# Optimization experiments

Hardware: AMD Instinct MI355X
Metric: run time of the kernel (lower is better)

## Reference

```python
"""One layer of a hybrid autoregressive decoder trunk with Hymba-style parallel head groups.

Inputs:
  x  (BATCH, SEQ, D_MODEL) float32 residual stream
  c  (BATCH, D_MODEL) float32 per-sequence conditioning vector
  plus per-layer parameters stacked on a leading DEPTH axis.
Output: (BATCH, SEQ, D_MODEL).

Per layer:
  mix sub-layer: RMSNorm -> adaLN shift/scale -> ONE input projection whose columns are
    split into [q | k | v] for 8 dilated sliding-window attention heads (LongNet mixture of
    dilations (128,1),(512,4),(2048,16), QK-norm, ALiBi, causal) and [u] for 64 S5 channel
    groups (16 channels each, 64-dim complex diagonal state, ZOH, associative scan) + GLU;
    each branch RMS-normalised, concatenated, ONE output projection, adaLN gate, residual.
  channel sub-layer: RMSNorm -> adaLN shift/scale -> squared-ReLU MLP -> adaLN gate, residual.
"""
import math
import jax, jax.numpy as jnp
from jax import lax

D_MODEL = 2048
BATCH = 4
SEQ = 8192
DEPTH = 1

MIX_WIDTH = D_MODEL
ATTN_WIDTH = D_MODEL // 2
HEAD_DIM = 128
N_HEADS = ATTN_WIDTH // HEAD_DIM
DILATION_PATTERNS = ((128, 1), (512, 4), (2048, 16))
SSM_WIDTH = MIX_WIDTH - ATTN_WIDTH
SSM_GROUP = 16
N_SSM_GROUPS = SSM_WIDTH // SSM_GROUP
STATE_DIM = 64
SSM_CHUNK = 128
IN_WIDTH = 3 * ATTN_WIDTH + SSM_WIDTH
D_FF = 4 * D_MODEL
N_MOD = 6
EPS = 1e-6
DT_MIN = 1e-3
DT_MAX = 1e-1


def rms_norm(x, g):
    xf = x.astype(jnp.float32)
    y = xf * lax.rsqrt(jnp.mean(xf * xf, axis=-1, keepdims=True) + EPS) * g.astype(jnp.float32)
    return y.astype(x.dtype)


def alibi_slopes(n_heads):
    return 2.0 ** (-8.0 * (jnp.arange(n_heads, dtype=jnp.float32) + 1.0) / n_heads)


def dilated_pattern(q, k, v, slopes, window, dilation):
    """Causal attention of each query to positions t, t-d, t-2d, ..., t-window.
    q,k,v: (B,S,H,E) float32. Returns normalised output (B,S,H,E) and log-sum-exp (B,S,H).
    Keys are gathered by stride: position t = i*d + r lives in residue stream r at index i,
    so the pattern becomes a width-(window/d) causal band in each residue stream."""
    b, s, h, e = q.shape
    n = window // dilation
    L = s // dilation
    nb = -(-L // n)
    Lp = nb * n

    def to_blocks(t):
        t = t.reshape(b, L, dilation, h, e)
        t = jnp.pad(t, ((0, 0), (0, Lp - L), (0, 0), (0, 0), (0, 0)))
        return t.reshape(b, nb, n, dilation, h, e)

    def with_prev(t):
        prev = jnp.pad(t, ((0, 0), (1, 0), (0, 0), (0, 0), (0, 0), (0, 0)))[:, :-1]
        return jnp.concatenate([prev, t], axis=2)

    qb = to_blocks(q)
    kw = with_prev(to_blocks(k))
    vw = with_prev(to_blocks(v))
    scores = jnp.einsum('bnqrhe,bnkrhe->bnrhqk', qb, kw) * (HEAD_DIM ** -0.5)

    qi = jnp.arange(n)[:, None]
    ki = jnp.arange(2 * n)[None, :]
    steps = qi - ki + n
    key_idx = jnp.arange(nb)[:, None, None] * n - n + ki
    valid = (steps >= 0) & (steps <= n) & (key_idx >= 0)
    bias = -slopes[:, None, None] * (steps * dilation).astype(jnp.float32)
    scores = scores + bias[None, None, None]
    scores = jnp.where(valid[None, :, None, None], scores, -jnp.inf)

    m = jnp.max(scores, axis=-1, keepdims=True)
    p = jnp.exp(scores - m)
    denom = jnp.sum(p, axis=-1, keepdims=True)
    out = jnp.einsum('bnrhqk,bnkrhe->bnqrhe', p, vw)
    denom_q = jnp.moveaxis(denom[..., 0], -1, 2)
    lse_q = jnp.moveaxis(m[..., 0], -1, 2) + jnp.log(denom_q)
    out = out / denom_q[..., None]
    out = out.reshape(b, Lp, dilation, h, e)[:, :L].reshape(b, s, h, e)
    lse = lse_q.reshape(b, Lp, dilation, h)[:, :L].reshape(b, s, h)
    return out, lse


def dilated_attention(q, k, v):
    """LongNet mixture of dilations: per-pattern outputs weighted by their softmax denominators."""
    slopes = alibi_slopes(N_HEADS)
    outs, lses = [], []
    for window, dilation in DILATION_PATTERNS:
        o, l = dilated_pattern(q, k, v, slopes, window, dilation)
        outs.append(o)
        lses.append(l)
    w = jax.nn.softmax(jnp.stack(lses, axis=0), axis=0)
    return jnp.sum(w[..., None] * jnp.stack(outs, axis=0), axis=0)


def _ssm_combine(e_i, e_j):
    a_i, b_i = e_i
    a_j, b_j = e_j
    return a_j * a_i, a_j * b_i + b_j


def s5_mixer(u, lam_re, lam_im, log_step, b_re, b_im, c_re, c_im, d_skip):
    """S5 diagonal complex SSM, one 64-dim state per group of 16 channels (MIMO).
    u: (B,S,SSM_WIDTH). Returns Re(C h) + D u, shape (B,S,SSM_WIDTH) float32."""
    bsz, s, _ = u.shape
    uf = u.astype(jnp.float32).reshape(bsz, s, N_SSM_GROUPS, SSM_GROUP)
    lam = lax.complex(lam_re.astype(jnp.float32), lam_im.astype(jnp.float32))
    step = jnp.exp(log_step.astype(jnp.float32))[:, None]
    a_bar = jnp.exp(lam * step)
    b_mat = lax.complex(b_re.astype(jnp.float32), b_im.astype(jnp.float32))
    b_bar = ((a_bar - 1.0) / lam)[..., None] * b_mat
    c_mat = lax.complex(c_re.astype(jnp.float32), c_im.astype(jnp.float32))
    n_chunks = s // SSM_CHUNK
    u_chunks = uf.reshape(bsz, n_chunks, SSM_CHUNK, N_SSM_GROUPS, SSM_GROUP).transpose(1, 0, 2, 3, 4)
    a_full = jnp.broadcast_to(a_bar, (bsz, SSM_CHUNK, N_SSM_GROUPS, STATE_DIM))

    def segment(h, u_c):
        bu = jnp.einsum('blgi,gpi->blgp', u_c.astype(jnp.complex64), b_bar)
        bu = bu.at[:, 0].add(a_bar * h)
        _, hs = lax.associative_scan(_ssm_combine, (a_full, bu), axis=1)
        y = jnp.real(jnp.einsum('blgp,gip->blgi', hs, c_mat))
        return hs[:, -1], y

    h0 = jnp.zeros((bsz, N_SSM_GROUPS, STATE_DIM), jnp.complex64)
    _, ys = lax.scan(segment, h0, u_chunks)
    y = ys.transpose(1, 0, 2, 3, 4).reshape(bsz, s, N_SSM_GROUPS, SSM_GROUP)
    y = y + d_skip.astype(jnp.float32).reshape(N_SSM_GROUPS, SSM_GROUP) * uf
    return y.reshape(bsz, s, SSM_WIDTH)


def hybrid_layer(x, c, w_ada, b_ada, norm1_g, w_in, q_norm_g, k_norm_g, lam_re, lam_im,
                 log_step, b_re, b_im, c_re, c_im, d_skip, w_glu, b_glu, attn_out_g,
                 ssm_out_g, w_out, norm2_g, w_ff1, w_ff2):
    bsz, s, _ = x.shape
    mod = (jax.nn.silu(c) @ w_ada + b_ada)[:, None, :]
    sh1, sc1, g1, sh2, sc2, g2 = jnp.split(mod, N_MOD, axis=-1)

    h = rms_norm(x, norm1_g) * (1.0 + sc1) + sh1
    proj = h @ w_in
    q, k, v, u = jnp.split(proj, [ATTN_WIDTH, 2 * ATTN_WIDTH, 3 * ATTN_WIDTH], axis=-1)
    q = rms_norm(q.reshape(bsz, s, N_HEADS, HEAD_DIM), q_norm_g).astype(jnp.float32)
    k = rms_norm(k.reshape(bsz, s, N_HEADS, HEAD_DIM), k_norm_g).astype(jnp.float32)
    v = v.reshape(bsz, s, N_HEADS, HEAD_DIM).astype(jnp.float32)
    attn = dilated_attention(q, k, v).reshape(bsz, s, ATTN_WIDTH).astype(x.dtype)

    y = jax.nn.gelu(s5_mixer(u, lam_re, lam_im, log_step, b_re, b_im, c_re, c_im, d_skip)).astype(x.dtype)
    ssm = y * jax.nn.sigmoid(y @ w_glu + b_glu)

    mixed = jnp.concatenate([rms_norm(attn, attn_out_g), rms_norm(ssm, ssm_out_g)], axis=-1) @ w_out
    x = x + g1 * mixed

    h2 = rms_norm(x, norm2_g) * (1.0 + sc2) + sh2
    ff = jnp.square(jax.nn.relu(h2 @ w_ff1)) @ w_ff2
    return x + g2 * ff


def setup_inputs(seed: int = 0) -> dict:
    key = jax.random.key(seed)
    ks = jax.random.split(key, 26)
    f32 = jnp.float32
    nrm = lambda k, shape, scale: jax.random.normal(k, shape, f32) * scale
    G, P = N_SSM_GROUPS, STATE_DIM
    lam_im_base = jnp.pi * jnp.arange(P, dtype=f32)
    return {
        "x": nrm(ks[0], (BATCH, SEQ, D_MODEL), 1.0),
        "c": nrm(ks[1], (BATCH, D_MODEL), 1.0),
        "w_ada": nrm(ks[2], (DEPTH, D_MODEL, N_MOD * D_MODEL), 0.5 * D_MODEL ** -0.5),
        "b_ada": nrm(ks[3], (DEPTH, N_MOD * D_MODEL), 0.01),
        "norm1_g": 1.0 + nrm(ks[4], (DEPTH, D_MODEL), 0.01),
        "w_in": nrm(ks[5], (DEPTH, D_MODEL, IN_WIDTH), D_MODEL ** -0.5),
        "q_norm_g": 1.0 + nrm(ks[6], (DEPTH, HEAD_DIM), 0.01),
        "k_norm_g": 1.0 + nrm(ks[7], (DEPTH, HEAD_DIM), 0.01),
        "lam_re": -0.5 + nrm(ks[8], (DEPTH, G, P), 0.01),
        "lam_im": lam_im_base + nrm(ks[9], (DEPTH, G, P), 0.01),
        "log_step": jax.random.uniform(ks[10], (DEPTH, G), f32, math.log(DT_MIN), math.log(DT_MAX)),
        "b_re": nrm(ks[11], (DEPTH, G, P, SSM_GROUP), (2.0 * SSM_GROUP) ** -0.5),
        "b_im": nrm(ks[12], (DEPTH, G, P, SSM_GROUP), (2.0 * SSM_GROUP) ** -0.5),
        "c_re": nrm(ks[13], (DEPTH, G, SSM_GROUP, P), (2.0 * P) ** -0.5),
        "c_im": nrm(ks[14], (DEPTH, G, SSM_GROUP, P), (2.0 * P) ** -0.5),
        "d_skip": nrm(ks[15], (DEPTH, SSM_WIDTH), 1.0),
        "w_glu": nrm(ks[16], (DEPTH, SSM_WIDTH, SSM_WIDTH), SSM_WIDTH ** -0.5),
        "b_glu": nrm(ks[17], (DEPTH, SSM_WIDTH), 0.01),
        "attn_out_g": 1.0 + nrm(ks[18], (DEPTH, ATTN_WIDTH), 0.01),
        "ssm_out_g": 1.0 + nrm(ks[19], (DEPTH, SSM_WIDTH), 0.01),
        "w_out": nrm(ks[20], (DEPTH, MIX_WIDTH, D_MODEL), MIX_WIDTH ** -0.5),
        "norm2_g": 1.0 + nrm(ks[21], (DEPTH, D_MODEL), 0.01),
        "w_ff1": nrm(ks[22], (DEPTH, D_MODEL, D_FF), D_MODEL ** -0.5),
        "w_ff2": nrm(ks[23], (DEPTH, D_FF, D_MODEL), D_FF ** -0.5),
    }


def reference(x, c, w_ada, b_ada, norm1_g, w_in, q_norm_g, k_norm_g, lam_re, lam_im, log_step,
              b_re, b_im, c_re, c_im, d_skip, w_glu, b_glu, attn_out_g, ssm_out_g, w_out,
              norm2_g, w_ff1, w_ff2):
    for l in range(DEPTH):
        x = hybrid_layer(x, c, w_ada[l], b_ada[l], norm1_g[l], w_in[l], q_norm_g[l], k_norm_g[l],
                         lam_re[l], lam_im[l], log_step[l], b_re[l], b_im[l], c_re[l], c_im[l],
                         d_skip[l], w_glu[l], b_glu[l], attn_out_g[l], ssm_out_g[l], w_out[l],
                         norm2_g[l], w_ff1[l], w_ff2[l])
    return x
```

## Files before the change

### kernel.hip

```cpp
#include <hip/hip_runtime.h>
#include <hip/hip_cooperative_groups.h>
#include <cstdio>
#include <cstdint>
namespace cg = cooperative_groups;

#ifndef PH_MASK
#define PH_MASK 0xFFF
#endif
#ifndef DUP_MASK
#define DUP_MASK 0
#endif
#define NREP(k) ((((DUP_MASK) >> (k)) & 1) ? 2 : 1)
#ifndef ONE_LAUNCH
#define ONE_LAUNCH 1
#endif

#define LAS __attribute__((address_space(3)))
typedef unsigned short bf16_t;
typedef short bf16x8 __attribute__((ext_vector_type(8)));
typedef short s16x4 __attribute__((ext_vector_type(4)));
typedef float f32x4 __attribute__((ext_vector_type(4)));
typedef float f32x2 __attribute__((ext_vector_type(2)));
typedef unsigned u32x4 __attribute__((ext_vector_type(4)));
typedef unsigned u32x2 __attribute__((ext_vector_type(2)));
typedef __bf16 bf16x2_t __attribute__((ext_vector_type(2)));

constexpr int DM = 2048, BATCH = 4, SEQ = 8192, MTOK = BATCH * SEQ;
constexpr int AW = 1024, HD = 128, NH = 8, SW = 1024, NG = 64, GS = 16, NP = 64;
constexpr int INW = 4096, DFF = 8192, NMODC = 6 * DM;
constexpr int LS = 32;
constexpr int NSC = SEQ / LS;
constexpr int RPG = BATCH * NSC;
constexpr int KU = GS * LS;
constexpr int KA = KU + 128;
constexpr int NT = GS * LS;
constexpr int MSSM = NG * RPG;
constexpr float EPS = 1e-6f;
constexpr float QSCALE = 0.08838834764831845f * 1.4426950408889634f;

constexpr size_t MiB = 1u << 20;
constexpr size_t WS_CTL = 0, CTL_BYTES = 1 * MiB;
constexpr size_t WS_MODP = 1 * MiB;
constexpr size_t WS_MOD = 3 * MiB;
constexpr size_t WS_AL = 4 * MiB;
constexpr size_t WS_WIN = 8 * MiB;
constexpr size_t WS_WGLU = 24 * MiB;
constexpr size_t WS_WOUT = 26 * MiB;
constexpr size_t WS_WFF1 = 34 * MiB;
constexpr size_t WS_WFF2 = 66 * MiB;
constexpr size_t WS_TW = 98 * MiB;
constexpr size_t WS_WS = 138 * MiB;
constexpr size_t WS_XN = 160 * MiB;
constexpr size_t WS_ASSM = 288 * MiB;
constexpr size_t WS_SLOC = 368 * MiB;
constexpr size_t WS_QKV = 400 * MiB;
constexpr size_t WS_ATTP = 592 * MiB;
constexpr size_t WS_LSE = 784 * MiB;
constexpr size_t WS_YACT = 788 * MiB;
constexpr size_t WS_SSMO = 852 * MiB;
constexpr size_t WS_ACT = 288 * MiB;
constexpr size_t WS_H2 = 852 * MiB;
constexpr size_t WS_SSQ = 512 * 1024;
constexpr size_t WS_BIAS2 = 3 * MiB + 512 * 1024;
constexpr size_t WS_END = 980 * MiB;
static_assert(WS_TW + (size_t)NG * NT * KA * 2 <= WS_WS && WS_WS + (size_t)NG * 256 * KU * 2 <= WS_XN, "ws map");
static_assert(WS_ASSM + (size_t)MSSM * KA * 2 <= WS_SLOC && WS_SLOC + (size_t)MSSM * 128 * 4 <= WS_QKV, "ws map");
static_assert(WS_ACT + (size_t)MTOK * DFF * 2 <= WS_SSMO, "ws map");

constexpr int LDS_BYTES = 151552;
constexpr int NPH = 12;

__device__ __forceinline__ unsigned pk2(float lo, float hi) { f32x2 v = {lo, hi}; bf16x2_t b = __builtin_convertvector(v, bf16x2_t); return __builtin_bit_cast(unsigned, b); }
__device__ __forceinline__ float bflo(unsigned w) { return __uint_as_float(w << 16); }
__device__ __forceinline__ float bfhi(unsigned w) { return __uint_as_float(w & 0xffff0000u); }
__device__ __forceinline__ float wave_sum(float v) {
#pragma unroll
    for (int o = 1; o < 64; o <<= 1) v += __shfl_xor(v, o);
    return v;
}
#define LDS_WAIT() asm volatile("s_waitcnt lgkmcnt(0)" ::: "memory")

namespace pg8 {
#define PG8_LAS __attribute__((address_space(3)))
constexpr int BM = 256, BK = 64, HALF = 128, HTB = HALF * BK * 2, STAGE_BYTES = 8 * HTB, NXCD = 8, WGM = 8;
__host__ __device__ __forceinline__ int lds_byte(int r, int c) { const int st = (r >> 4) * 2 + (c >> 5), rr = r & 15, cc = c & 31, ob = rr * 64 + cc * 2; return st * 1024 + (ob ^ (((ob >> 9) & 1) << 5)); }
__host__ __device__ __forceinline__ void stage_rc(int b, int& R, int& C) { const int st = b / 1024, sb = b % 1024, swz = sb ^ (((sb >> 9) & 1) << 5); R = (st >> 1) * 16 + swz / 64; C = (st & 1) * 32 + (swz % 64) / 2; }
__host__ __device__ __forceinline__ int perm32(int rho) { const int n = rho >> 4, i = rho & 15; return 8 * (i >> 2) + 4 * n + (i & 3); }

struct Unit { int pm, pn; };
struct Gemm { const bf16_t* A; const bf16_t* Bt; int M, N, K, lda, ldb, bgrp; size_t bgstride; };

struct StaticOrder {
    int nM, nN, nwg, G, c;
    __device__ void init(int M, int N, int G_, int c_) { nM = M / BM; nN = N / BM; nwg = nM * nN; G = G_; c = c_; }
    __device__ bool next(int i, Unit& u) const {
        const long L = (long)i * G + c; if (L >= nwg) return false;
        int wgid = (int)L; { const int q = nwg / NXCD, r = nwg % NXCD, xcd = wgid % NXCD, off = wgid / NXCD; wgid = (xcd < r ? xcd * (q + 1) : r * (q + 1) + (xcd - r) * q) + off; }
        const int nig = WGM * nN, gid = wgid / nig, fm = gid * WGM, gsz = (nM - fm) < WGM ? (nM - fm) : WGM;
        u.pm = fm + ((wgid % nig) % gsz); u.pn = (wgid % nig) / gsz; return true;
    }
};

#ifndef PG8_RELAX
#define PG8_RELAX 1
#endif
template <class Epi>
__device__ __forceinline__ void gemm_phase(PG8_LAS unsigned char* lds, const Gemm g, const StaticOrder& S, const Epi& E) {
    const int tid = threadIdx.x, wid = __builtin_amdgcn_readfirstlane(tid >> 6), lane = tid & 63, wr = wid >> 2, wc = wid & 3, fr = lane & 15, fq = lane >> 4;
    const int K = g.K, nt = K / BK;
    unsigned voffA[2], voffB[2];
#pragma unroll
    for (int i = 0; i < 2; ++i) { int R, C; stage_rc(tid * 16 + i * 8192, R, C); const int Rb = Epi::PERM ? ((R & ~31) + perm32(R & 31)) : R;
        voffA[i] = (unsigned)(R * g.lda + C) * 2u; voffB[i] = (unsigned)(Rb * g.ldb + C) * 2u; }
    const size_t kstep = (size_t)(BK * 2);
    const size_t hstepA = (size_t)HALF * g.lda * 2, hstepB = (size_t)HALF * g.ldb * 2;
    const size_t tstepA = 2 * hstepA, tstepB = 2 * hstepB;
    const unsigned ldsw = (unsigned)wid * 1024u;
    const int aoff = lds_byte(wr * 64 + fr, fq * 8), boff = lds_byte(wc * 32 + fr, fq * 8);
#define PG8_SA(b, h) (((b) * 2 + (h)) * HTB)
#define PG8_SB(b, h) ((4 + (b) * 2 + (h)) * HTB)
#define PG8_STAGE(bufoff, gbase, voff) do { _Pragma("unroll") for (int _i = 0; _i < 2; ++_i) \
        __builtin_amdgcn_global_load_lds((const unsigned*)((const char*)(gbase) + (voff)[_i]), (PG8_LAS unsigned*)(lds + (bufoff) + ldsw + _i * 8192), 16, 0, 0); } while (0)
#define PG8_LDA(dst, b, h) do { _Pragma("unroll") for (int m = 0; m < 4; ++m) _Pragma("unroll") for (int k = 0; k < 2; ++k) dst[m][k] = *(const PG8_LAS bf16x8*)(lds + PG8_SA(b, h) + aoff + m * 2048 + k * 1024); } while (0)
#define PG8_LDB(dst, b, h) do { _Pragma("unroll") for (int n = 0; n < 2; ++n) _Pragma("unroll") for (int k = 0; k < 2; ++k) dst[n][k] = *(const PG8_LAS bf16x8*)(lds + PG8_SB(b, h) + boff + n * 2048 + k * 1024); } while (0)
#define PG8_MMA(ai, bj, At, Bt) do { __builtin_amdgcn_s_setprio(1); _Pragma("unroll") for (int m = 0; m < 4; ++m) _Pragma("unroll") for (int n = 0; n < 2; ++n) _Pragma("unroll") for (int k = 0; k < 2; ++k) \
        acc[ai][bj][m][n] = __builtin_amdgcn_mfma_f32_16x16x32_bf16(Bt[n][k], At[m][k], acc[ai][bj][m][n], 0, 0, 0); __builtin_amdgcn_s_setprio(0); } while (0)
#define PG8_WAIT_V(n) asm volatile("s_waitcnt vmcnt(" #n ")" ::: "memory")
#define PG8_WAIT_L(n) asm volatile("s_waitcnt lgkmcnt(" #n ")" ::: "memory")
#define PG8_WAIT_SEL_N(flag, NREL) asm volatile("s_cmp_eq_u32 %0, 0\n\ts_cbranch_scc1 1f\n\ts_waitcnt vmcnt(" #NREL ")\n\ts_branch 2f\n1:\n\ts_waitcnt vmcnt(8)\n2:" :: "s"(flag) : "memory", "scc")
#define PG8_WAIT_SEL(flag) do { if (Epi::NVM >= 48) PG8_WAIT_SEL_N(flag, 56); else if (Epi::NVM >= 32) PG8_WAIT_SEL_N(flag, 40); else PG8_WAIT_SEL_N(flag, 24); } while (0)
#define PG8_BAR __builtin_amdgcn_s_barrier()
#define PG8_SCHED __builtin_amdgcn_sched_barrier(0)
#define PG8_BBASE(u) ((const char*)g.Bt + (size_t)(u).pn * tstepB + (g.bgrp ? (size_t)((u).pm / g.bgrp) * g.bgstride : (size_t)0))
    Unit cur, nxt; int ui = 0;
    if (!S.next(0, cur)) return;
    f32x4 acc[2][2][4][2];
#pragma unroll
    for (int a = 0; a < 2; ++a)
#pragma unroll
        for (int b = 0; b < 2; ++b)
#pragma unroll
            for (int m = 0; m < 4; ++m)
#pragma unroll
                for (int n = 0; n < 2; ++n) acc[a][b][m][n] = (f32x4){0.f, 0.f, 0.f, 0.f};
    bf16x8 At[4][2], B0[2][2], B1[2][2];
    const char* cA = (const char*)g.A + (size_t)cur.pm * tstepA; const char* cB = PG8_BBASE(cur);
    PG8_STAGE(PG8_SB(0, 0), cB, voffB); PG8_STAGE(PG8_SB(0, 1), cB + hstepB, voffB); PG8_STAGE(PG8_SA(0, 0), cA, voffA); PG8_STAGE(PG8_SA(0, 1), cA + hstepA, voffA);
    if (wr == 1) PG8_BAR;
    PG8_WAIT_V(2); PG8_BAR;
    PG8_STAGE(PG8_SB(1, 0), cB + kstep, voffB); PG8_STAGE(PG8_SA(1, 0), cA + kstep, voffA); PG8_STAGE(PG8_SB(1, 1), cB + hstepB + kstep, voffB);
    PG8_WAIT_V(6); PG8_BAR;
    for (;;) {
        const bool has_next = S.next(ui + 1, nxt);
        const char* nA = has_next ? (const char*)g.A + (size_t)nxt.pm * tstepA : cA; const char* nB = has_next ? PG8_BBASE(nxt) : cB;
        for (int t = 0; t < nt; t += 2) {
            const bool last = (t == nt - 2);
            const char* a1 = cA + (size_t)(t + 1) * kstep;
            const char* a2 = last ? nA : cA + (size_t)(t + 2) * kstep; const char* b2 = last ? nB : cB + (size_t)(t + 2) * kstep;
            const char* a3 = a2 + kstep; const char* b3 = b2 + kstep;
            const int pe = __builtin_amdgcn_readfirstlane((PG8_RELAX && t == 0 && ui > 0) ? 1 : 0);
            PG8_LDB(B0, 0, 0); PG8_LDB(B1, 0, 1); PG8_SCHED; PG8_LDA(At, 0, 0); PG8_STAGE(PG8_SA(1, 1), a1 + hstepA, voffA);
            PG8_WAIT_SEL(pe); PG8_WAIT_L(0); PG8_BAR; PG8_MMA(0, 0, At, B0); PG8_MMA(0, 1, At, B1); PG8_BAR; PG8_SCHED;
            PG8_LDA(At, 0, 1); PG8_STAGE(PG8_SB(0, 0), b2, voffB); PG8_STAGE(PG8_SB(0, 1), b2 + hstepB, voffB); PG8_STAGE(PG8_SA(0, 0), a2, voffA);
            PG8_WAIT_SEL(pe); PG8_WAIT_L(0); PG8_BAR; PG8_MMA(1, 0, At, B0); PG8_MMA(1, 1, At, B1); PG8_BAR; PG8_SCHED;
            PG8_LDB(B0, 1, 0); PG8_LDB(B1, 1, 1); PG8_SCHED; PG8_LDA(At, 1, 0); PG8_STAGE(PG8_SA(0, 1), a2 + hstepA, voffA);
            PG8_WAIT_V(8); PG8_WAIT_L(0); PG8_BAR; PG8_MMA(0, 0, At, B0); PG8_MMA(0, 1, At, B1); PG8_BAR; PG8_SCHED;
            PG8_LDA(At, 1, 1); PG8_STAGE(PG8_SB(1, 0), b3, voffB); PG8_STAGE(PG8_SB(1, 1), b3 + hstepB, voffB); PG8_STAGE(PG8_SA(1, 0), a3, voffA);
            PG8_WAIT_V(8); PG8_WAIT_L(0); PG8_BAR; PG8_MMA(1, 0, At, B0); PG8_MMA(1, 1, At, B1); PG8_BAR; PG8_SCHED;
        }
        if (wr == 0) PG8_BAR;
        E(acc, cur, wr, wc, fr, fq);
        if (!has_next) break;
#pragma unroll
        for (int a = 0; a < 2; ++a)
#pragma unroll
            for (int b = 0; b < 2; ++b)
#pragma unroll
                for (int m = 0; m < 4; ++m)
#pragma unroll
                    for (int n = 0; n < 2; ++n) acc[a][b][m][n] = (f32x4){0.f, 0.f, 0.f, 0.f};
        cur = nxt; cA = nA; cB = nB; ++ui;
        if (wr == 1) PG8_BAR;
    }
    PG8_WAIT_V(0);
    PG8_BAR;
#undef PG8_SA
#undef PG8_SB
#undef PG8_STAGE
#undef PG8_LDA
#undef PG8_LDB
#undef PG8_MMA
#undef PG8_WAIT_V
#undef PG8_WAIT_L
#undef PG8_WAIT_SEL
#undef PG8_WAIT_SEL_N
#undef PG8_BAR
#undef PG8_SCHED
#undef PG8_BBASE
}

__device__ __forceinline__ u32x4 pack8(const f32x4 v0, const f32x4 v1) { u32x4 w; w.x = pk2(v0[0], v0[1]); w.y = pk2(v0[2], v0[3]); w.z = pk2(v1[0], v1[1]); w.w = pk2(v1[2], v1[3]); return w; }

struct EpiProj {
    static constexpr bool PERM = true; static constexpr int NVM = 16;
    bf16_t* QKV; bf16_t* ASSM; const float* qg; const float* kg; PG8_LAS float* red;
    __device__ __forceinline__ void operator()(const f32x4 (&acc)[2][2][4][2], const Unit& u, int wr, int wc, int fr, int fq) const {
        const int row0 = u.pm * BM + wr * 64 + fr;
        if (u.pn < 8) {
#pragma unroll
            for (int ai = 0; ai < 2; ++ai)
#pragma unroll
                for (int m = 0; m < 4; ++m)
#pragma unroll
                    for (int bj = 0; bj < 2; ++bj) { const f32x4 v0 = acc[ai][bj][m][0], v1 = acc[ai][bj][m][1];
                        float ss = (v0[0] * v0[0] + v0[1] * v0[1]) + (v0[2] * v0[2] + v0[3] * v0[3]) + (v1[0] * v1[0] + v1[1] * v1[1]) + (v1[2] * v1[2] + v1[3] * v1[3]);
                        ss += __shfl_xor(ss, 16); ss += __shfl_xor(ss, 32);
                        if (fq == 0) red[((ai * HALF + wr * 64 + m * 16 + fr) * 2 + bj) * 4 + wc] = ss; }
            asm volatile("s_waitcnt lgkmcnt(0)" ::: "memory"); __builtin_amdgcn_s_barrier(); asm volatile("" ::: "memory");
            const float* gp = (u.pn < 4) ? qg : kg; const float gsc = (u.pn < 4) ? QSCALE : 1.0f;
            f32x4 g0 = *(const f32x4*)(gp + wc * 32 + 8 * fq), g1 = *(const f32x4*)(gp + wc * 32 + 8 * fq + 4); g0 = g0 * gsc; g1 = g1 * gsc;
            const int col0 = u.pn * BM + wc * 32 + 8 * fq;
#pragma unroll
            for (int ai = 0; ai < 2; ++ai)
#pragma unroll
                for (int m = 0; m < 4; ++m) { bf16_t* rowp = QKV + (size_t)(row0 + ai * HALF + m * 16) * 3072 + col0;
#pragma unroll
                    for (int bj = 0; bj < 2; ++bj) { const f32x4 pr = *(const PG8_LAS f32x4*)(red + ((ai * HALF + wr * 64 + m * 16 + fr) * 2 + bj) * 4);
                        const float rstd = rsqrtf(((pr[0] + pr[1]) + (pr[2] + pr[3])) * (1.f / HD) + EPS);
                        *(u32x4*)(rowp + bj * HALF) = pack8(acc[ai][bj][m][0] * rstd * g0, acc[ai][bj][m][1] * rstd * g1); } }
        } else if (u.pn < 12) {
            const int col0 = u.pn * BM + wc * 32 + 8 * fq;
#pragma unroll
            for (int ai = 0; ai < 2; ++ai)
#pragma unroll
                for (int m = 0; m < 4; ++m) { bf16_t* rowp = QKV + (size_t)(row0 + ai * HALF + m * 16) * 3072 + col0;
#pragma unroll
                    for (int bj = 0; bj < 2; ++bj) *(u32x4*)(rowp + bj * HALF) = pack8(acc[ai][bj][m][0], acc[ai][bj][m][1]); }
        } else {
#pragma unroll
            for (int ai = 0; ai < 2; ++ai)
#pragma unroll
                for (int m = 0; m < 4; ++m) { const int row = row0 + ai * HALF + m * 16; const int b = row / SEQ, tt = row % SEQ, sc = tt / LS, s = tt % LS;
#pragma unroll
                    for (int bj = 0; bj < 2; ++bj) { const int colu = (u.pn - 12) * BM + bj * HALF + wc * 32 + 8 * fq; const int gg = colu >> 4, j0 = colu & 15;
                        bf16_t* dst = ASSM + ((size_t)gg * RPG + (size_t)b * NSC + sc) * KA + s * 16 + j0;
                        *(u32x4*)dst = pack8(acc[ai][bj][m][0], acc[ai][bj][m][1]); } }
        }
    }
};
struct EpiSloc {
    static constexpr bool PERM = false; static constexpr int NVM = 16;
    float* SLOC;
    __device__ __forceinline__ void operator()(const f32x4 (&acc)[2][2][4][2], const Unit& u, int wr, int wc, int fr, int fq) const {
        const int row0 = u.pm * BM + wr * 64 + fr, col0 = wc * 32 + 4 * fq;
#pragma unroll
        for (int ai = 0; ai < 2; ++ai)
#pragma unroll
            for (int m = 0; m < 4; ++m) { float* rowp = SLOC + (size_t)(row0 + ai * HALF + m * 16) * 128 + col0;
#pragma unroll
                for (int n = 0; n < 2; ++n) *(f32x4*)(rowp + n * 16) = acc[ai][0][m][n]; }
    }
};
__device__ __forceinline__ float gelu_tanh(float v) {
    const float z = 0.7978845608028654f * (v + 0.044715f * v * v * v);
    const float e = __expf(2.f * z);
    const float th = 1.f - 2.f / (1.f + e);
    return 0.5f * v * (1.f + th);
}
struct EpiY {
    static constexpr bool PERM = true; static constexpr int NVM = 16;
    const bf16_t* ASSM; bf16_t* YACT; const float* dskip;
    __device__ __forceinline__ void operator()(const f32x4 (&acc)[2][2][4][2], const Unit& u, int wr, int wc, int fr, int fq) const {
        const int row0 = u.pm * BM + wr * 64 + fr;
#pragma unroll
        for (int ai = 0; ai < 2; ++ai)
#pragma unroll
            for (int m = 0; m < 4; ++m) { const int R = row0 + ai * HALF + m * 16; const int gg = R / RPG, rem = R % RPG, b = rem / NSC, sc = rem % NSC;
#pragma unroll
                for (int bj = 0; bj < 2; ++bj) { const int c = u.pn * BM + bj * HALF + wc * 32 + 8 * fq; const int t = c >> 4, i0 = c & 15;
                    const u32x4 uw = *(const u32x4*)(ASSM + (size_t)R * KA + c);
                    const f32x4 d0 = *(const f32x4*)(dskip + gg * 16 + i0), d1 = *(const f32x4*)(dskip + gg * 16 + i0 + 4);
                    f32x4 v0 = acc[ai][bj][m][0], v1 = acc[ai][bj][m][1];
                    v0[0] += d0[0] * bflo(uw.x); v0[1] += d0[1] * bfhi(uw.x); v0[2] += d0[2] * bflo(uw.y); v0[3] += d0[3] * bfhi(uw.y);
                    v1[0] += d1[0] * bflo(uw.z); v1[1] += d1[1] * bfhi(uw.z); v1[2] += d1[2] * bflo(uw.w); v1[3] += d1[3] * bfhi(uw.w);
#pragma unroll
                    for (int e = 0; e < 4; ++e) { v0[e] = gelu_tanh(v0[e]); v1[e] = gelu_tanh(v1[e]); }
                    const size_t tok = (size_t)b * SEQ + (size_t)sc * LS + t;
                    *(u32x4*)(YACT + tok * SW + gg * 16 + i0) = pack8(v0, v1); } }
    }
};
struct EpiGlu {
    static constexpr bool PERM = true; static constexpr int NVM = 16;
    const bf16_t* YACT; bf16_t* SSMO; const float* bglu;
    __device__ __forceinline__ void operator()(const f32x4 (&acc)[2][2][4][2], const Unit& u, int wr, int wc, int fr, int fq) const {
        const int row0 = u.pm * BM + wr * 64 + fr, col0 = u.pn * BM + wc * 32 + 8 * fq;
#pragma unroll
        for (int ai = 0; ai < 2; ++ai)
#pragma unroll
            for (int m = 0; m < 4; ++m) { const size_t ro = (size_t)(row0 + ai * HALF + m * 16) * SW + col0;
#pragma unroll
                for (int bj = 0; bj < 2; ++bj) { const u32x4 yw = *(const u32x4*)(YACT + ro + bj * HALF);
                    const f32x4 b0 = *(const f32x4*)(bglu + col0 + bj * HALF), b1 = *(const f32x4*)(bglu + col0 + bj * HALF + 4);
                    f32x4 v0 = acc[ai][bj][m][0] + b0, v1 = acc[ai][bj][m][1] + b1;
#pragma unroll
                    for (int e = 0; e < 4; ++e) { v0[e] = 1.f / (1.f + __expf(-v0[e])); v1[e] = 1.f / (1.f + __expf(-v1[e])); }
                    v0[0] *= bflo(yw.x); v0[1] *= bfhi(yw.x); v0[2] *= bflo(yw.y); v0[3] *= bfhi(yw.y);
                    v1[0] *= bflo(yw.z); v1[1] *= bfhi(yw.z); v1[2] *= bflo(yw.w); v1[3] *= bfhi(yw.w);
                    *(u32x4*)(SSMO + ro + bj * HALF) = pack8(v0, v1); } }
    }
};
struct EpiRes {
    static constexpr bool PERM = false; static constexpr int NVM = 32;
    const float* base; float* out; const float* gate;
    __device__ __forceinline__ void operator()(const f32x4 (&acc)[2][2][4][2], const Unit& u, int wr, int wc, int fr, int fq) const {
        const int row0 = u.pm * BM + wr * 64 + fr, col0 = u.pn * BM + wc * 32 + 4 * fq;
        const int b = (u.pm * BM) / SEQ;
        f32x4 gv[2][2];
#pragma unroll
        for (int bj = 0; bj < 2; ++bj)
#pragma unroll
            for (int n = 0; n < 2; ++n) gv[bj][n] = *(const f32x4*)(gate + (size_t)b * NMODC + col0 + bj * HALF + n * 16);
#pragma unroll
        for (int ai = 0; ai < 2; ++ai)
#pragma unroll
            for (int m = 0; m < 4; ++m) { const size_t off = (size_t)(row0 + ai * HALF + m * 16) * DM + col0;
#pragma unroll
                for (int bj = 0; bj < 2; ++bj)
#pragma unroll
                    for (int n = 0; n < 2; ++n) { const f32x4 bs = *(const f32x4*)(base + off + bj * HALF + n * 16);
                        *(f32x4*)(out + off + bj * HALF + n * 16) = bs + gv[bj][n] * acc[ai][bj][m][n]; }
                asm volatile("" ::: "memory"); }
    }
};
struct EpiSqRelu {
    static constexpr bool PERM = true; static constexpr int NVM = 16;
    bf16_t* O;
    __device__ __forceinline__ void operator()(const f32x4 (&acc)[2][2][4][2], const Unit& u, int wr, int wc, int fr, int fq) const {
        const int row0 = u.pm * BM + wr * 64 + fr, col0 = u.pn * BM + wc * 32 + 8 * fq;
#pragma unroll
        for (int ai = 0; ai < 2; ++ai)
#pragma unroll
            for (int m = 0; m < 4; ++m) { bf16_t* rowp = O + (size_t)(row0 + ai * HALF + m * 16) * DFF + col0;
#pragma unroll
                for (int bj = 0; bj < 2; ++bj) { f32x4 v0 = acc[ai][bj][m][0], v1 = acc[ai][bj][m][1];
#pragma unroll
                    for (int e = 0; e < 4; ++e) { const float a0 = fmaxf(v0[e], 0.f), a1 = fmaxf(v1[e], 0.f); v0[e] = a0 * a0; v1[e] = a1 * a1; }
                    *(u32x4*)(rowp + bj * HALF) = pack8(v0, v1); } }
    }
};

struct EpiResN {
    static constexpr bool PERM = true; static constexpr int NVM = 48;
    const float* base; float* out; const float* gate; const float* n2g; const float* sc2; bf16_t* H2; float* SSQ;
    __device__ __forceinline__ void operator()(const f32x4 (&acc)[2][2][4][2], const Unit& u, int wr, int wc, int fr, int fq) const {
        const int row0 = u.pm * BM + wr * 64 + fr, col0 = u.pn * BM + wc * 32 + 8 * fq;
        const int b = (u.pm * BM) / SEQ;
        f32x4 gv[2][2], gn[2][2];
#pragma unroll
        for (int bj = 0; bj < 2; ++bj)
#pragma unroll
            for (int n = 0; n < 2; ++n) { const int c = col0 + bj * HALF + 4 * n; gv[bj][n] = *(const f32x4*)(gate + (size_t)b * NMODC + c);
                gn[bj][n] = *(const f32x4*)(n2g + c) * (*(const f32x4*)(sc2 + (size_t)b * NMODC + c) + 1.0f); }
#pragma unroll
        for (int ai = 0; ai < 2; ++ai)
#pragma unroll
            for (int m = 0; m < 4; ++m) { const int row = row0 + ai * HALF + m * 16; const size_t off = (size_t)row * DM + col0; float ss = 0.f;
#pragma unroll
                for (int bj = 0; bj < 2; ++bj) { f32x4 x1[2];
#pragma unroll
                    for (int n = 0; n < 2; ++n) { const f32x4 bs = *(const f32x4*)(base + off + bj * HALF + 4 * n); x1[n] = bs + gv[bj][n] * acc[ai][bj][m][n];
                        *(f32x4*)(out + off + bj * HALF + 4 * n) = x1[n]; ss += (x1[n][0] * x1[n][0] + x1[n][1] * x1[n][1]) + (x1[n][2] * x1[n][2] + x1[n][3] * x1[n][3]); }
                    *(u32x4*)(H2 + off + bj * HALF) = pack8(x1[0] * gn[bj][0], x1[1] * gn[bj][1]); }
                ss += __shfl_xor(ss, 16); ss += __shfl_xor(ss, 32);
                if (fq == 0) atomicAdd(SSQ + row, ss);
                asm volatile("" ::: "memory"); }
    }
};
struct EpiSqReluN {
    static constexpr bool PERM = true; static constexpr int NVM = 16;
    bf16_t* O; const float* SSQ; const float* bias2;
    __device__ __forceinline__ void operator()(const f32x4 (&acc)[2][2][4][2], const Unit& u, int wr, int wc, int fr, int fq) const {
        const int row0 = u.pm * BM + wr * 64 + fr, col0 = u.pn * BM + wc * 32 + 8 * fq;
        const int b = (u.pm * BM) / SEQ;
        f32x4 bv[2][2];
#pragma unroll
        for (int bj = 0; bj < 2; ++bj)
#pragma unroll
            for (int n = 0; n < 2; ++n) bv[bj][n] = *(const f32x4*)(bias2 + (size_t)b * DFF + col0 + bj * HALF + 4 * n);
#pragma unroll
        for (int ai = 0; ai < 2; ++ai)
#pragma unroll
            for (int m = 0; m < 4; ++m) { const int row = row0 + ai * HALF + m * 16; const float rstd = rsqrtf(SSQ[row] * (1.f / DM) + EPS);
                bf16_t* rowp = O + (size_t)row * DFF + col0;
#pragma unroll
                for (int bj = 0; bj < 2; ++bj) { f32x4 v0 = acc[ai][bj][m][0] * rstd + bv[bj][0], v1 = acc[ai][bj][m][1] * rstd + bv[bj][1];
#pragma unroll
                    for (int e = 0; e < 4; ++e) { const float a0 = fmaxf(v0[e], 0.f), a1 = fmaxf(v1[e], 0.f); v0[e] = a0 * a0; v1[e] = a1 * a1; }
                    *(u32x4*)(rowp + bj * HALF) = pack8(v0, v1); } }
    }
};
}

struct Args { const float* in[24]; float* out; unsigned char* ws; int ph_lo, ph_hi; };
enum { I_X = 0, I_C, I_WADA, I_BADA, I_N1G, I_WIN, I_QG, I_KG, I_LRE, I_LIM, I_LSTEP, I_BRE, I_BIM, I_CRE, I_CIM, I_DSKIP, I_WGLU, I_BGLU, I_AOG, I_SOG, I_WOUT, I_N2G, I_WFF1, I_WFF2 };

__device__ __forceinline__ void p0_mod_item(const float* c, const float* w_ada, float* MODP, LAS unsigned char* lds, int item, int tid, int wave, int lane) {
    const int cgi = item % 48, ks = item / 48;
    LAS float* sc = (LAS float*)lds; LAS float* red = (LAS float*)(lds + 4096);
    __syncthreads();
    for (int u = tid; u < 1024; u += 512) { const int b = u >> 8, kk = u & 255; const float v = c[b * DM + ks * 256 + kk]; sc[u] = v / (1.f + __expf(-v)); }
    __syncthreads();
    f32x4 acc[4];
#pragma unroll
    for (int b = 0; b < 4; ++b) acc[b] = (f32x4){0.f, 0.f, 0.f, 0.f};
    const float* wp = w_ada + (size_t)(ks * 256 + wave * 32) * NMODC + cgi * 256 + lane * 4;
#pragma unroll 8
    for (int kk = 0; kk < 32; ++kk) {
        const f32x4 w = *(const f32x4*)(wp + (size_t)kk * NMODC);
#pragma unroll
        for (int b = 0; b < 4; ++b) { const float s = sc[b * 256 + wave * 32 + kk]; acc[b] += w * s; }
    }
#pragma unroll
    for (int b = 0; b < 4; ++b) *(LAS f32x4*)(red + (wave * 4 + b) * 256 + lane * 4) = acc[b];
    __syncthreads();
    for (int u = tid; u < 1024; u += 512) { const int b = u >> 8, col = u & 255; float s = 0.f;
#pragma unroll
        for (int w = 0; w < 8; ++w) s += red[(w * 4 + b) * 256 + col];
        MODP[(size_t)(ks * 4 + b) * NMODC + cgi * 256 + col] = s; }
}

__device__ __forceinline__ void p0_transpose_item(const float* W, int K, int N, bf16_t* WT, LAS float* scr, int item, int lane) {
    const int nblk = N / 32, kb = item / nblk, nb = item % nblk, k0 = 64 * kb, n0 = 32 * nb;
// ... 280 lines not shown
        __syncthreads();
        LAS float* scr = (LAS float*)(lds + wave * 16384);
        constexpr int T_IN = (DM / 64) * (INW / 32), T_GLU = (SW / 64) * (SW / 32), T_OUT = (DM / 64) * (DM / 32), T_FF1 = (DM / 64) * (DFF / 32), T_FF2 = (DFF / 64) * (DM / 32);
        for (int it = gw; it < T_IN + T_GLU + T_OUT + T_FF1 + T_FF2; it += NGW) {
            int r = it;
            if (r < T_IN) { p0_transpose_item(a.in[I_WIN], DM, INW, WIN, scr, r, lane); continue; } r -= T_IN;
            if (r < T_GLU) { p0_transpose_item(a.in[I_WGLU], SW, SW, WGLU, scr, r, lane); continue; } r -= T_GLU;
            if (r < T_OUT) { p0_transpose_item(a.in[I_WOUT], DM, DM, WOUT, scr, r, lane); continue; } r -= T_OUT;
            if (r < T_FF1) { p0_transpose_item(a.in[I_WFF1], DM, DFF, WFF1, scr, r, lane); continue; } r -= T_FF1;
            p0_transpose_item(a.in[I_WFF2], DFF, DM, WFF2, scr, r, lane);
        }
    }
    SEAM(0);
    if (IN(1)) for (int rep = 0; rep < NREP(1); ++rep) {
        { const int t = bid * 512 + tid; if (t < 4 * NMODC) { float s = a.in[I_BADA][t % NMODC];
#pragma unroll
            for (int k = 0; k < 8; ++k) s += MODP[(size_t)k * 4 * NMODC + t];
            MOD[t] = s; } }
        norm_mod_phase(a.in[I_X], XN, a.in[I_N1G], MODP + 0, MODP + DM, 8, a.in[I_BADA] + 0, a.in[I_BADA] + DM, gw, lane);
        {
            const int b = gw >> 9, w0 = gw & 511;
            float sh[4][8];
#pragma unroll
            for (int j = 0; j < 4; ++j) { const int k0 = (j * 64 + lane) * 8;
                f32x4 s0 = *(const f32x4*)(a.in[I_BADA] + 3 * DM + k0), s1 = *(const f32x4*)(a.in[I_BADA] + 3 * DM + k0 + 4);
#pragma unroll 1
                for (int sidx = 0; sidx < 8; ++sidx) { s0 += *(const f32x4*)(MODP + (size_t)sidx * 4 * NMODC + (size_t)b * NMODC + 3 * DM + k0); s1 += *(const f32x4*)(MODP + (size_t)sidx * 4 * NMODC + (size_t)b * NMODC + 3 * DM + k0 + 4); }
                sh[j][0] = s0[0]; sh[j][1] = s0[1]; sh[j][2] = s0[2]; sh[j][3] = s0[3]; sh[j][4] = s1[0]; sh[j][5] = s1[1]; sh[j][6] = s1[2]; sh[j][7] = s1[3]; }
            float* BIAS2 = (float*)(ws + WS_BIAS2);
            for (int n = w0; n < DFF; n += 512) {
                const u32x4* wr_ = (const u32x4*)(WFF1 + (size_t)n * DM) + lane; float acc = 0.f;
#pragma unroll
                for (int j = 0; j < 4; ++j) { const u32x4 w = wr_[64 * j];
                    acc += sh[j][0] * bflo(w.x) + sh[j][1] * bfhi(w.x) + sh[j][2] * bflo(w.y) + sh[j][3] * bfhi(w.y) + sh[j][4] * bflo(w.z) + sh[j][5] * bfhi(w.z) + sh[j][6] * bflo(w.w) + sh[j][7] * bfhi(w.w); }
                acc = wave_sum(acc);
                if (lane == 0) BIAS2[(size_t)b * DFF + n] = acc;
            }
        }
    }
    SEAM(1);
    if (IN(2)) for (int rep = 0; rep < NREP(2); ++rep) {
        pg8::Gemm g{XN, WIN, MTOK, INW, DM, DM, DM, 0, 0}; pg8::StaticOrder S; S.init(MTOK, INW, G, bid);
        pg8::EpiProj E{QKV, ASSM, a.in[I_QG], a.in[I_KG], (LAS float*)(lds + pg8::STAGE_BYTES)};
        pg8::gemm_phase<pg8::EpiProj>(lds, g, S, E);
    }
    SEAM(2);
    if (IN(3)) {
        pg8::Gemm g{ASSM, WSm, MSSM, 256, KU, KA, KU, RPG / 256, (size_t)256 * KU * 2}; pg8::StaticOrder S; S.init(MSSM, 256, G, bid);
        pg8::EpiSloc E{SLOC};
        pg8::gemm_phase<pg8::EpiSloc>(lds, g, S, E);
    }
    SEAM(3);
    if (IN(4)) {
        if (wave == 0) for (int it = bid; it < BATCH * NG; it += G) {
            const int b = it >> 6, g = it & 63; const int p = lane;
            const float alr = AL[(g * 64 + p) * 2], ali = AL[(g * 64 + p) * 2 + 1];
            float hr = 0.f, hi_ = 0.f;
            const size_t R0 = (size_t)g * RPG + (size_t)b * NSC;
            for (int sc0 = 0; sc0 < NSC; sc0 += 32) {
                float sr[32], si[32];
#pragma unroll
                for (int k = 0; k < 32; ++k) { sr[k] = SLOC[(R0 + sc0 + k) * 128 + p]; si[k] = SLOC[(R0 + sc0 + k) * 128 + 64 + p]; }
#pragma unroll
                for (int k = 0; k < 32; ++k) { bf16_t* dst = ASSM + (R0 + sc0 + k) * KA + KU + p;
                    dst[0] = (bf16_t)(pk2(hr, 0.f) & 0xffffu); dst[64] = (bf16_t)(pk2(hi_, 0.f) & 0xffffu);
                    const float nr = alr * hr - ali * hi_ + sr[k], ni = alr * hi_ + ali * hr + si[k]; hr = nr; hi_ = ni; }
            }
        }
    }
    SEAM(4);
    if (IN(5)) {
        for (int rep = 0; rep < NREP(12); ++rep) {
            pg8::Gemm g{ASSM, TW, MSSM, NT, KA, KA, KA, RPG / 256, (size_t)NT * KA * 2}; pg8::StaticOrder S; S.init(MSSM, NT, G, bid);
            pg8::EpiY E{ASSM, YACT, a.in[I_DSKIP]};
            pg8::gemm_phase<pg8::EpiY>(lds, g, S, E);
        }
        for (int rep = 0; rep < NREP(5); ++rep)
        for (int it = vbid; it < 3 * BATCH * NH * 64; it += G) attn_item(QKV, ATTP, LSE, lds, it, tid, wave, lane);
        __syncthreads();
    }
    SEAM(5);
    if (IN(6)) {
        pg8::Gemm g{YACT, WGLU, MTOK, SW, SW, SW, SW, 0, 0}; pg8::StaticOrder S; S.init(MTOK, SW, G, bid);
        pg8::EpiGlu E{YACT, SSMO, a.in[I_BGLU]};
        pg8::gemm_phase<pg8::EpiGlu>(lds, g, S, E);
    }
    SEAM(6);
    if (IN(7)) for (int rep = 0; rep < NREP(7); ++rep) {
        const float* aog = a.in[I_AOG]; const float* sog = a.in[I_SOG];
        for (int m = gw; m < MTOK; m += NGW) {
            float av[2][8], sv[2][8]; float assq = 0.f, sssq = 0.f;
#pragma unroll
            for (int i = 0; i < 2; ++i) { const int e0 = (i * 64 + lane) * 8, hh = e0 >> 7;
                const float l0 = LSE[((size_t)0 * MTOK + m) * 8 + hh], l1 = LSE[((size_t)1 * MTOK + m) * 8 + hh], l2 = LSE[((size_t)2 * MTOK + m) * 8 + hh];
                const float ml = fmaxf(l0, fmaxf(l1, l2)); float w0 = __expf(l0 - ml), w1 = __expf(l1 - ml), w2 = __expf(l2 - ml); const float iw = 1.f / (w0 + w1 + w2); w0 *= iw; w1 *= iw; w2 *= iw;
                const u32x4 x0 = *(const u32x4*)(ATTP + ((size_t)0 * MTOK + m) * AW + e0), x1 = *(const u32x4*)(ATTP + ((size_t)1 * MTOK + m) * AW + e0), x2 = *(const u32x4*)(ATTP + ((size_t)2 * MTOK + m) * AW + e0);
                av[i][0] = w0 * bflo(x0.x) + w1 * bflo(x1.x) + w2 * bflo(x2.x); av[i][1] = w0 * bfhi(x0.x) + w1 * bfhi(x1.x) + w2 * bfhi(x2.x);
                av[i][2] = w0 * bflo(x0.y) + w1 * bflo(x1.y) + w2 * bflo(x2.y); av[i][3] = w0 * bfhi(x0.y) + w1 * bfhi(x1.y) + w2 * bfhi(x2.y);
                av[i][4] = w0 * bflo(x0.z) + w1 * bflo(x1.z) + w2 * bflo(x2.z); av[i][5] = w0 * bfhi(x0.z) + w1 * bfhi(x1.z) + w2 * bfhi(x2.z);
                av[i][6] = w0 * bflo(x0.w) + w1 * bflo(x1.w) + w2 * bflo(x2.w); av[i][7] = w0 * bfhi(x0.w) + w1 * bfhi(x1.w) + w2 * bfhi(x2.w);
                const u32x4 y = *(const u32x4*)(SSMO + (size_t)m * SW + e0);
                sv[i][0] = bflo(y.x); sv[i][1] = bfhi(y.x); sv[i][2] = bflo(y.y); sv[i][3] = bfhi(y.y); sv[i][4] = bflo(y.z); sv[i][5] = bfhi(y.z); sv[i][6] = bflo(y.w); sv[i][7] = bfhi(y.w);
#pragma unroll
                for (int e = 0; e < 8; ++e) { assq += av[i][e] * av[i][e]; sssq += sv[i][e] * sv[i][e]; } }
            const float ra = rsqrtf(wave_sum(assq) * (1.f / AW) + EPS), rs = rsqrtf(wave_sum(sssq) * (1.f / SW) + EPS);
#pragma unroll
            for (int i = 0; i < 2; ++i) { const int e0 = (i * 64 + lane) * 8;
                const f32x4 ga0 = *(const f32x4*)(aog + e0), ga1 = *(const f32x4*)(aog + e0 + 4), gs0 = *(const f32x4*)(sog + e0), gs1 = *(const f32x4*)(sog + e0 + 4);
                u32x4 oa, os;
                oa.x = pk2(av[i][0] * ra * ga0[0], av[i][1] * ra * ga0[1]); oa.y = pk2(av[i][2] * ra * ga0[2], av[i][3] * ra * ga0[3]); oa.z = pk2(av[i][4] * ra * ga1[0], av[i][5] * ra * ga1[1]); oa.w = pk2(av[i][6] * ra * ga1[2], av[i][7] * ra * ga1[3]);
                os.x = pk2(sv[i][0] * rs * gs0[0], sv[i][1] * rs * gs0[1]); os.y = pk2(sv[i][2] * rs * gs0[2], sv[i][3] * rs * gs0[3]); os.z = pk2(sv[i][4] * rs * gs1[0], sv[i][5] * rs * gs1[1]); os.w = pk2(sv[i][6] * rs * gs1[2], sv[i][7] * rs * gs1[3]);
                *(u32x4*)(XN + (size_t)m * DM + e0) = oa; *(u32x4*)(XN + (size_t)m * DM + AW + e0) = os; }
        }
    }
    SEAM(7);
    if (IN(8)) {
        pg8::Gemm g{XN, WOUT, MTOK, DM, DM, DM, DM, 0, 0}; pg8::StaticOrder S; S.init(MTOK, DM, G, bid);
        pg8::EpiResN E{a.in[I_X], a.out, MOD + 2 * DM, a.in[I_N2G], MOD + 4 * DM, (bf16_t*)(ws + WS_H2), (float*)(ws + WS_SSQ)};
        pg8::gemm_phase<pg8::EpiResN>(lds, g, S, E);
    }
    SEAM(8);
    if (IN(10)) for (int rep = 0; rep < NREP(10); ++rep) {
        pg8::Gemm g{(const bf16_t*)(ws + WS_H2), WFF1, MTOK, DFF, DM, DM, DM, 0, 0}; pg8::StaticOrder S; S.init(MTOK, DFF, G, bid);
        pg8::EpiSqReluN E{ACT, (const float*)(ws + WS_SSQ), (const float*)(ws + WS_BIAS2)};
        pg8::gemm_phase<pg8::EpiSqReluN>(lds, g, S, E);
    }
    SEAM(10);
    if (IN(11)) {
        pg8::Gemm g{ACT, WFF2, MTOK, DM, DFF, DFF, DFF, 0, 0}; pg8::StaticOrder S; S.init(MTOK, DM, G, bid);
        pg8::EpiRes E{a.out, a.out, MOD + 5 * DM};
        pg8::gemm_phase<pg8::EpiRes>(lds, g, S, E);
// ... 28 lines not shown
```

Measured before the change: 3.355 ms.

## Overlap attention work with SSM prefix scan and simplify GEMM vmcnt waits

During the sequential SSM prefix-scan phase, only 32 blocks now run the scan, with all 8 waves of each block handling one (batch, group) item apiece instead of only wave 0. The remaining blocks each take up to three attention items early. Phase 5 then processes only the remaining attention items. Separately, the GEMM's relaxed per-epilogue vmcnt wait at the start of each unit is replaced with a fixed vmcnt(8) wait. The intent is to fill idle blocks during the latency-bound scan. The risks are load imbalance if the scan on 32 blocks becomes the critical path, and extra stalls from losing the relaxed wait.

```diff
diff --git a/kernel.hip b/kernel.hip
--- a/kernel.hip
+++ b/kernel.hip
@@ -69,6 +69,9 @@
 
 constexpr int LDS_BYTES = 151552;
 constexpr int NPH = 12;
+constexpr int ATT_NIT = 3 * BATCH * NH * 64;
+constexpr int PFX_BLOCKS = 32, ATT_EARLY_PER = 3;
+constexpr int ATT_NIT5 = ATT_NIT - (256 - PFX_BLOCKS) * ATT_EARLY_PER;
 
 __device__ __forceinline__ unsigned pk2(float lo, float hi) { f32x2 v = {lo, hi}; bf16x2_t b = __builtin_convertvector(v, bf16x2_t); return __builtin_bit_cast(unsigned, b); }
 __device__ __forceinline__ float bflo(unsigned w) { return __uint_as_float(w << 16); }
@@ -101,9 +104,6 @@
     }
 };
 
-#ifndef PG8_RELAX
-#define PG8_RELAX 1
-#endif
 template <class Epi>
 __device__ __forceinline__ void gemm_phase(PG8_LAS unsigned char* lds, const Gemm g, const StaticOrder& S, const Epi& E) {
     const int tid = threadIdx.x, wid = __builtin_amdgcn_readfirstlane(tid >> 6), lane = tid & 63, wr = wid >> 2, wc = wid & 3, fr = lane & 15, fq = lane >> 4;
@@ -127,8 +127,6 @@
         acc[ai][bj][m][n] = __builtin_amdgcn_mfma_f32_16x16x32_bf16(Bt[n][k], At[m][k], acc[ai][bj][m][n], 0, 0, 0); __builtin_amdgcn_s_setprio(0); } while (0)
 #define PG8_WAIT_V(n) asm volatile("s_waitcnt vmcnt(" #n ")" ::: "memory")
 #define PG8_WAIT_L(n) asm volatile("s_waitcnt lgkmcnt(" #n ")" ::: "memory")
-#define PG8_WAIT_SEL_N(flag, NREL) asm volatile("s_cmp_eq_u32 %0, 0\n\ts_cbranch_scc1 1f\n\ts_waitcnt vmcnt(" #NREL ")\n\ts_branch 2f\n1:\n\ts_waitcnt vmcnt(8)\n2:" :: "s"(flag) : "memory", "scc")
-#define PG8_WAIT_SEL(flag) do { if (Epi::NVM >= 48) PG8_WAIT_SEL_N(flag, 56); else if (Epi::NVM >= 32) PG8_WAIT_SEL_N(flag, 40); else PG8_WAIT_SEL_N(flag, 24); } while (0)
 #define PG8_BAR __builtin_amdgcn_s_barrier()
 #define PG8_SCHED __builtin_amdgcn_sched_barrier(0)
 #define PG8_BBASE(u) ((const char*)g.Bt + (size_t)(u).pn * tstepB + (g.bgrp ? (size_t)((u).pm / g.bgrp) * g.bgstride : (size_t)0))
@@ -158,11 +156,10 @@
             const char* a1 = cA + (size_t)(t + 1) * kstep;
             const char* a2 = last ? nA : cA + (size_t)(t + 2) * kstep; const char* b2 = last ? nB : cB + (size_t)(t + 2) * kstep;
             const char* a3 = a2 + kstep; const char* b3 = b2 + kstep;
-            const int pe = __builtin_amdgcn_readfirstlane((PG8_RELAX && t == 0 && ui > 0) ? 1 : 0);
             PG8_LDB(B0, 0, 0); PG8_LDB(B1, 0, 1); PG8_SCHED; PG8_LDA(At, 0, 0); PG8_STAGE(PG8_SA(1, 1), a1 + hstepA, voffA);
-            PG8_WAIT_SEL(pe); PG8_WAIT_L(0); PG8_BAR; PG8_MMA(0, 0, At, B0); PG8_MMA(0, 1, At, B1); PG8_BAR; PG8_SCHED;
+            PG8_WAIT_V(8); PG8_WAIT_L(0); PG8_BAR; PG8_MMA(0, 0, At, B0); PG8_MMA(0, 1, At, B1); PG8_BAR; PG8_SCHED;
             PG8_LDA(At, 0, 1); PG8_STAGE(PG8_SB(0, 0), b2, voffB); PG8_STAGE(PG8_SB(0, 1), b2 + hstepB, voffB); PG8_STAGE(PG8_SA(0, 0), a2, voffA);
-            PG8_WAIT_SEL(pe); PG8_WAIT_L(0); PG8_BAR; PG8_MMA(1, 0, At, B0); PG8_MMA(1, 1, At, B1); PG8_BAR; PG8_SCHED;
+            PG8_WAIT_V(8); PG8_WAIT_L(0); PG8_BAR; PG8_MMA(1, 0, At, B0); PG8_MMA(1, 1, At, B1); PG8_BAR; PG8_SCHED;
             PG8_LDB(B0, 1, 0); PG8_LDB(B1, 1, 1); PG8_SCHED; PG8_LDA(At, 1, 0); PG8_STAGE(PG8_SA(0, 1), a2 + hstepA, voffA);
             PG8_WAIT_V(8); PG8_WAIT_L(0); PG8_BAR; PG8_MMA(0, 0, At, B0); PG8_MMA(0, 1, At, B1); PG8_BAR; PG8_SCHED;
             PG8_LDA(At, 1, 1); PG8_STAGE(PG8_SB(1, 0), b3, voffB); PG8_STAGE(PG8_SB(1, 1), b3 + hstepB, voffB); PG8_STAGE(PG8_SA(1, 0), a3, voffA);
@@ -192,8 +189,6 @@
 #undef PG8_MMA
 #undef PG8_WAIT_V
 #undef PG8_WAIT_L
-#undef PG8_WAIT_SEL
-#undef PG8_WAIT_SEL_N
 #undef PG8_BAR
 #undef PG8_SCHED
 #undef PG8_BBASE
@@ -202,7 +197,7 @@
 __device__ __forceinline__ u32x4 pack8(const f32x4 v0, const f32x4 v1) { u32x4 w; w.x = pk2(v0[0], v0[1]); w.y = pk2(v0[2], v0[3]); w.z = pk2(v1[0], v1[1]); w.w = pk2(v1[2], v1[3]); return w; }
 
 struct EpiProj {
-    static constexpr bool PERM = true; static constexpr int NVM = 16;
+    static constexpr bool PERM = true;
     bf16_t* QKV; bf16_t* ASSM; const float* qg; const float* kg; PG8_LAS float* red;
     __device__ __forceinline__ void operator()(const f32x4 (&acc)[2][2][4][2], const Unit& u, int wr, int wc, int fr, int fq) const {
         const int row0 = u.pm * BM + wr * 64 + fr;
@@ -249,7 +244,7 @@
     }
 };
 struct EpiSloc {
-    static constexpr bool PERM = false; static constexpr int NVM = 16;
+    static constexpr bool PERM = false;
     float* SLOC;
     __device__ __forceinline__ void operator()(const f32x4 (&acc)[2][2][4][2], const Unit& u, int wr, int wc, int fr, int fq) const {
         const int row0 = u.pm * BM + wr * 64 + fr, col0 = wc * 32 + 4 * fq;
@@ -268,7 +263,7 @@
     return 0.5f * v * (1.f + th);
 }
 struct EpiY {
-    static constexpr bool PERM = true; static constexpr int NVM = 16;
+    static constexpr bool PERM = true;
     const bf16_t* ASSM; bf16_t* YACT; const float* dskip;
     __device__ __forceinline__ void operator()(const f32x4 (&acc)[2][2][4][2], const Unit& u, int wr, int wc, int fr, int fq) const {
         const int row0 = u.pm * BM + wr * 64 + fr;
@@ -290,7 +285,7 @@
     }
 };
 struct EpiGlu {
-    static constexpr bool PERM = true; static constexpr int NVM = 16;
+    static constexpr bool PERM = true;
     const bf16_t* YACT; bf16_t* SSMO; const float* bglu;
     __device__ __forceinline__ void operator()(const f32x4 (&acc)[2][2][4][2], const Unit& u, int wr, int wc, int fr, int fq) const {
         const int row0 = u.pm * BM + wr * 64 + fr, col0 = u.pn * BM + wc * 32 + 8 * fq;
@@ -310,7 +305,7 @@
     }
 };
 struct EpiRes {
-    static constexpr bool PERM = false; static constexpr int NVM = 32;
+    static constexpr bool PERM = false;
     const float* base; float* out; const float* gate;
     __device__ __forceinline__ void operator()(const f32x4 (&acc)[2][2][4][2], const Unit& u, int wr, int wc, int fr, int fq) const {
         const int row0 = u.pm * BM + wr * 64 + fr, col0 = u.pn * BM + wc * 32 + 4 * fq;
@@ -333,7 +328,7 @@
     }
 };
 struct EpiSqRelu {
-    static constexpr bool PERM = true; static constexpr int NVM = 16;
+    static constexpr bool PERM = true;
     bf16_t* O;
     __device__ __forceinline__ void operator()(const f32x4 (&acc)[2][2][4][2], const Unit& u, int wr, int wc, int fr, int fq) const {
         const int row0 = u.pm * BM + wr * 64 + fr, col0 = u.pn * BM + wc * 32 + 8 * fq;
@@ -350,7 +345,7 @@
 };
 
 struct EpiResN {
-    static constexpr bool PERM = true; static constexpr int NVM = 48;
+    static constexpr bool PERM = true;
     const float* base; float* out; const float* gate; const float* n2g; const float* sc2; bf16_t* H2; float* SSQ;
     __device__ __forceinline__ void operator()(const f32x4 (&acc)[2][2][4][2], const Unit& u, int wr, int wc, int fr, int fq) const {
         const int row0 = u.pm * BM + wr * 64 + fr, col0 = u.pn * BM + wc * 32 + 8 * fq;
@@ -377,7 +372,7 @@
     }
 };
 struct EpiSqReluN {
-    static constexpr bool PERM = true; static constexpr int NVM = 16;
+    static constexpr bool PERM = true;
     bf16_t* O; const float* SSQ; const float* bias2;
     __device__ __forceinline__ void operator()(const f32x4 (&acc)[2][2][4][2], const Unit& u, int wr, int wc, int fr, int fq) const {
         const int row0 = u.pm * BM + wr * 64 + fr, col0 = u.pn * BM + wc * 32 + 8 * fq;
@@ -764,7 +759,10 @@
     }
     SEAM(3);
     if (IN(4)) {
-        if (wave == 0) for (int it = bid; it < BATCH * NG; it += G) {
+        if (bid >= PFX_BLOCKS) {
+            for (int k = 0; k < ATT_EARLY_PER; ++k) { const int it = ATT_NIT5 + (bid - PFX_BLOCKS) + (G - PFX_BLOCKS) * k; if (it < ATT_NIT) attn_item(QKV, ATTP, LSE, lds, it, tid, wave, lane); }
+            __syncthreads();
+        } else for (int it = bid * 8 + wave; it < BATCH * NG; it += PFX_BLOCKS * 8) {
             const int b = it >> 6, g = it & 63; const int p = lane;
             const float alr = AL[(g * 64 + p) * 2], ali = AL[(g * 64 + p) * 2 + 1];
             float hr = 0.f, hi_ = 0.f;
@@ -788,7 +786,7 @@
             pg8::gemm_phase<pg8::EpiY>(lds, g, S, E);
         }
         for (int rep = 0; rep < NREP(5); ++rep)
-        for (int it = vbid; it < 3 * BATCH * NH * 64; it += G) attn_item(QKV, ATTP, LSE, lds, it, tid, wave, lane);
+        for (int it = vbid; it < ATT_NIT5; it += G) attn_item(QKV, ATTP, LSE, lds, it, tid, wave, lane);
         __syncthreads();
     }
     SEAM(5);
```

Result: no change. 3.345 ms (-0.3%).
